# Kernel tuning notes

Measured on AMD Instinct MI355X. Metric: run time of the kernel, lower is better.

## Reference

```python
import math
import jax
import jax.numpy as jnp
from jax import lax
import numpy as np

D_MODEL = 1024
BATCH = 32
SEQ = 2048
DEPTH = 2

CTX_LEN = 256
GRID_W = 64

GLA_HEADS = 6
GLA_DK = 32
GLA_DV = 64
GLA_GATE_RANK = 16
GLA_TAU = 16.0
GLA_CHUNK = 64
NAT_HEADS = 4
NAT_DH = 64
NAT_WIN_R = 8
NAT_WIN_C = 16
RW_HEADS = 6
RW_DH = 64
RW_DECAY_RANK = 64
RW_A_RANK = 64
RW_GATE_RANK = 128
RW_GN_EPS = 64e-5
RW_DECAY_SCALE = math.exp(-0.5)

ROPE_BASE = 10000.0
LN_EPS = 1e-5

GLA_QK = GLA_HEADS * GLA_DK
GLA_V = GLA_HEADS * GLA_DV
NAT_W = NAT_HEADS * NAT_DH
RW_W = RW_HEADS * RW_DH
MIX_WIDTH = GLA_V + NAT_W + RW_W
FFN_HIDDEN = ((8 * D_MODEL + 3 * 256 - 1) // (3 * 256)) * 256

GLA_SIZES = (GLA_QK, GLA_QK, GLA_V, GLA_V, 2 * GLA_GATE_RANK)
NAT_SIZES = (NAT_W, NAT_W, NAT_W)
RW_SIZES = (RW_W, RW_W, RW_W, 2 * RW_DECAY_RANK, 2 * RW_A_RANK, RW_GATE_RANK)
GLA_COLS = 2 * GLA_QK + 2 * GLA_V + 2 * GLA_GATE_RANK
NAT_COLS = 3 * NAT_W
RW_COLS = 3 * RW_W + 2 * RW_DECAY_RANK + 2 * RW_A_RANK + RW_GATE_RANK
IN_COLS = GLA_COLS + NAT_COLS + RW_COLS


def split_cols(t, sizes):
    return jnp.split(t, [int(s) for s in np.cumsum(sizes)[:-1]], axis=-1)


def layer_norm(x, w, b):
    xf = x.astype(jnp.float32)
    mu = jnp.mean(xf, axis=-1, keepdims=True)
    var = jnp.mean(jnp.square(xf - mu), axis=-1, keepdims=True)
    return (xf - mu) * lax.rsqrt(var + LN_EPS) * w.astype(jnp.float32) + b.astype(jnp.float32)


def rms_norm(x, w):
    xf = x.astype(jnp.float32)
    return xf * lax.rsqrt(jnp.mean(jnp.square(xf), axis=-1, keepdims=True) + LN_EPS) * w.astype(jnp.float32)


def group_norm_heads(x, w, b):
    xf = x.astype(jnp.float32)
    mu = jnp.mean(xf, axis=-1, keepdims=True)
    var = jnp.mean(jnp.square(xf - mu), axis=-1, keepdims=True)
    y = (xf - mu) * lax.rsqrt(var + RW_GN_EPS)
    return y * w.reshape(RW_HEADS, RW_DH).astype(jnp.float32) + b.reshape(RW_HEADS, RW_DH).astype(jnp.float32)


def ada_modulation(cvec, w_mod, b_mod):
    m = jax.nn.silu(cvec) @ w_mod + b_mod
    return jnp.split(m, 6, axis=-1)


def axial_rope_tables(n_tok, dim):
    t = jnp.arange(n_tok, dtype=jnp.int32)
    row = (t // GRID_W).astype(jnp.float32)
    col = (t % GRID_W).astype(jnp.float32)
    n_freq = dim // 4
    inv = ROPE_BASE ** (-jnp.arange(n_freq, dtype=jnp.float32) / n_freq)
    ang = jnp.concatenate([row[:, None] * inv, col[:, None] * inv], axis=-1)
    return jnp.cos(ang), jnp.sin(ang)


def apply_rope(x, cos, sin):
    xf = x.astype(jnp.float32)
    x1, x2 = xf[..., 0::2], xf[..., 1::2]
    c, s = cos[:, None, :], sin[:, None, :]
    return jnp.stack([x1 * c - x2 * s, x1 * s + x2 * c], axis=-1).reshape(x.shape)


def gla_chunked(q, k, v, logd, s0, with_out=True):
    B, H, L, DK = q.shape
    DV = v.shape[-1]
    C = GLA_CHUNK
    N = L // C
    q, k, v = (t.astype(jnp.float32).reshape(B, H, N, C, t.shape[-1]) for t in (q, k, v))
    b = jnp.cumsum(logd.astype(jnp.float32).reshape(B, H, N, C, DK), axis=3)
    b_last = b[:, :, :, -1]
    chunk_kv = jnp.einsum('bhnck,bhncv->bhnkv', k * jnp.exp(b_last[:, :, :, None] - b), v)

    def step(S, inp):
        dec, kv = inp
        return dec[..., None] * S + kv, S

    s_final, s_start = lax.scan(step, s0, (jnp.moveaxis(jnp.exp(b_last), 2, 0), jnp.moveaxis(chunk_kv, 2, 0)))
    if not with_out:
        return None, s_final
    q_e = q * jnp.exp(b)
    k_e = k * jnp.exp(-b)
    lower = jnp.tril(jnp.ones((C, C), dtype=bool))
    att = jnp.where(lower, jnp.einsum('bhnik,bhnjk->bhnij', q_e, k_e), 0.0)
    o = (jnp.einsum('bhnij,bhnjv->bhniv', att, v)
         + jnp.einsum('bhnik,bhnkv->bhniv', q_e, jnp.moveaxis(s_start, 0, 2)))
    return o.reshape(B, H, L, DV), s_final


def gla_two_way(q, k, v, logd2, s0f, s0b, with_out=True):
    of, sf = gla_chunked(q, k, v, logd2[0], s0f, with_out)
    rev = lambda t: jnp.flip(t, axis=2)
    ob, sb = gla_chunked(rev(q), rev(k), rev(v), rev(logd2[1]), s0b, with_out)
    o = of + rev(ob) if with_out else None
    return o, sf, sb


def gla_group(parts_l, parts_c, gate_up, gate_b, norm_w, rope, ctx_out):
    def prep(parts, rope_tab):
        q, k, v, g, dn = parts
        B, L, _ = q.shape
        q = q.reshape(B, L, GLA_HEADS, GLA_DK)
        k = k.reshape(B, L, GLA_HEADS, GLA_DK)
        if rope_tab is not None:
            q = apply_rope(q, *rope_tab)
            k = apply_rope(k, *rope_tab)
        z = jnp.einsum('blgr,grk->gblk', dn.reshape(B, L, 2, GLA_GATE_RANK), gate_up) + gate_b[:, None, None, :]
        logd = jax.nn.log_sigmoid(z.astype(jnp.float32)) / GLA_TAU
        logd = logd.reshape(2, B, L, GLA_HEADS, GLA_DK).transpose(0, 1, 3, 2, 4)
        bhld = lambda t: jnp.swapaxes(t, 1, 2)
        return (bhld(q) * GLA_DK ** -0.5, bhld(k), bhld(v.reshape(B, L, GLA_HEADS, GLA_DV)), logd, g)

    def readout(o, g):
        o = jnp.swapaxes(o, 1, 2)
        B, L = o.shape[:2]
        gate = jax.nn.silu(g.reshape(B, L, GLA_HEADS, GLA_DV).astype(jnp.float32))
        return (rms_norm(o, norm_w) * gate).reshape(B, L, GLA_V)

    qc, kc, vc, dc, gc = prep(parts_c, None)
    s0 = jnp.zeros((qc.shape[0], GLA_HEADS, GLA_DK, GLA_DV), jnp.float32)
    oc, sf, sb = gla_two_way(qc, kc, vc, dc, s0, s0, ctx_out)
    ql, kl, vl, dl, gl = prep(parts_l, rope)
    ol, _, _ = gla_two_way(ql, kl, vl, dl, sf, sb)
    return readout(ol, gl), (readout(oc, gc) if ctx_out else None)


def nat_group(parts_l, parts_c, rpb, ctx_out):
    ql, kl, vl = (t.reshape(t.shape[0], t.shape[1], NAT_HEADS, NAT_DH) for t in parts_l)
    qc, kc, vc = (t.reshape(t.shape[0], t.shape[1], NAT_HEADS, NAT_DH) for t in parts_c)
    B, L = ql.shape[:2]
    R = L // GRID_W
    KR = min(NAT_WIN_R, R)
    KC = NAT_WIN_C
    scale = NAT_DH ** -0.5
    r_idx = jnp.arange(R)
    rows = jnp.clip(r_idx - KR // 2, 0, R - KR)[:, None] + jnp.arange(KR)[None, :]
    cq = jnp.arange(GRID_W)
    col0 = jnp.clip(cq - KC // 2, 0, GRID_W - KC)
    in_win = (cq[None, :] >= col0[:, None]) & (cq[None, :] < col0[:, None] + KC)
    dr = rows - r_idx[:, None] + NAT_WIN_R - 1
    dc = jnp.clip(cq[None, :] - cq[:, None], -(KC - 1), KC - 1) + KC - 1
    bias = rpb[:, dr][:, :, :, dc].transpose(0, 1, 3, 2, 4)

    qg = ql.reshape(B, R, GRID_W, NAT_HEADS, NAT_DH)
    kg = kl.reshape(B, R, GRID_W, NAT_HEADS, NAT_DH)[:, rows]
    vg = vl.reshape(B, R, GRID_W, NAT_HEADS, NAT_DH)[:, rows]
    s_loc = jnp.einsum('brqhd,brkwhd->bhrqkw', qg, kg).astype(jnp.float32) * scale + bias
    s_loc = jnp.where(in_win[:, None, :], s_loc, -jnp.inf)
    s_ctx = jnp.einsum('brqhd,bchd->bhrqc', qg, kc).astype(jnp.float32) * scale
    n_loc = KR * GRID_W
    s = jnp.concatenate([s_loc.reshape(B, NAT_HEADS, R, GRID_W, n_loc), s_ctx], axis=-1)
    p = jax.nn.softmax(s, axis=-1)
    p_loc = p[..., :n_loc].reshape(B, NAT_HEADS, R, GRID_W, KR, GRID_W)
    o = (jnp.einsum('bhrqkw,brkwhd->brqhd', p_loc, vg.astype(jnp.float32))
         + jnp.einsum('bhrqc,bchd->brqhd', p[..., n_loc:], vc.astype(jnp.float32)))
    out_l = o.reshape(B, L, NAT_W)
    if not ctx_out:
        return out_l, None
    sc = jnp.einsum('bihd,bjhd->bhij', qc, kc).astype(jnp.float32) * scale
    oc = jnp.einsum('bhij,bjhd->bihd', jax.nn.softmax(sc, axis=-1), vc.astype(jnp.float32))
    return out_l, oc.reshape(B, qc.shape[1], NAT_W)


def centred_shift(y, mu):
    pad = jnp.pad(y, ((0, 0), (1, 1), (0, 0)))
    return y + (0.5 * (pad[:, :-2] + pad[:, 2:]) - y) * mu


def rwkv7_scan(r, w, k, v, kk, a, s0):
    def step(S, inp):
        r_t, w_t, k_t, v_t, kk_t, a_t = inp
        sa = jnp.einsum('bhvk,bhk->bhv', S, -kk_t)
        S = (S * w_t[:, :, None, :] + sa[..., None] * (kk_t * a_t)[:, :, None, :]
             + v_t[..., None] * k_t[:, :, None, :])
        return S, jnp.einsum('bhvk,bhk->bhv', S, r_t)

    s_final, o = lax.scan(step, s0, tuple(jnp.moveaxis(t, 1, 0) for t in (r, w, k, v, kk, a)))
    return jnp.moveaxis(o, 0, 1), s_final


def rwkv_group(P_l, P_c, mu, w0, wd2, a0, wa2, wg2, k_k, k_a, r_k, gn_w, gn_b, ctx_out):
    def heads(t):
        return t.reshape(t.shape[:-1] + (RW_HEADS, RW_DH)).astype(jnp.float32)

    def prep(P):
        y = centred_shift(P, mu)
        r, k, v, dd, ad, gd = split_cols(y, RW_SIZES)
        B, L, _ = r.shape
        d = w0[:, None, None] + jnp.einsum('blgr,grc->gblc', jnp.tanh(dd.reshape(B, L, 2, RW_DECAY_RANK)), wd2)
        w = jnp.exp(-RW_DECAY_SCALE * jax.nn.sigmoid(d.astype(jnp.float32)))
        a = jax.nn.sigmoid((a0[:, None, None] + jnp.einsum('blgr,grc->gblc', ad.reshape(B, L, 2, RW_A_RANK), wa2)).astype(jnp.float32))
        g = jax.nn.sigmoid(gd) @ wg2
        kk = heads(k * k_k)
        kk = kk * lax.rsqrt(jnp.sum(kk * kk, axis=-1, keepdims=True) + 1e-12)
        kmod = k[None].astype(jnp.float32) * (1.0 + (a - 1.0) * k_a)
        return heads(r), heads(w), heads(kmod), heads(v), kk, heads(a), g

    def two_way(st, s0f, s0b):
        r, w, k, v, kk, a, _ = st
        of, sf = rwkv7_scan(r, w[0], k[0], v, kk, a[0], s0f)
        rev = lambda t: jnp.flip(t, axis=1)
        ob, sb = rwkv7_scan(rev(r), rev(w[1]), rev(k[1]), rev(v), rev(kk), rev(a[1]), s0b)
        return of + rev(ob), sf, sb

    def readout(o, st):
        r, _, k, v, _, _, g = st
        B, L = o.shape[:2]
# ... rest of the reference not shown
```

## Files before the change

### kernel.hip

```cpp
#include <hip/hip_runtime.h>
#include <hip/hip_cooperative_groups.h>
#include <cstdio>
#include <cstdint>
namespace cg = cooperative_groups;
namespace pg8 {
#define PG8_LAS __attribute__((address_space(3)))
typedef unsigned short bf16_t;
typedef short bf16x8 __attribute__((ext_vector_type(8)));
typedef float f32x4 __attribute__((ext_vector_type(4)));
typedef unsigned u32x4 __attribute__((ext_vector_type(4)));
constexpr int BM = 256, BK = 64, HALF = 128, HTB = HALF * BK * 2  , STAGE_BYTES = 8 * HTB, NXCD = 8, WGM = 8;

__host__ __device__ __forceinline__ int lds_byte(int r, int c) { const int st = (r >> 4) * 2 + (c >> 5), rr = r & 15, cc = c & 31, ob = rr * 64 + cc * 2; return st * 1024 + (ob ^ (((ob >> 9) & 1) << 5)); }
__host__ __device__ __forceinline__ void stage_rc(int b, int& R, int& C) { const int st = b / 1024, sb = b % 1024, swz = sb ^ (((sb >> 9) & 1) << 5); R = (st >> 1) * 16 + swz / 64; C = (st & 1) * 32 + (swz % 64) / 2; }
__host__ __device__ __forceinline__ int perm32(int rho) { const int n = rho >> 4, i = rho & 15; return 8 * (i >> 2) + 4 * n + (i & 3); }

struct Unit { int pm, pn; };
struct Gemm { const bf16_t* A; const bf16_t* Bt; int M, N, K; };

struct StaticOrder {
    int nM, nN, nwg, G, c;
    __host__ __device__ void init(int M, int N, int G_, int c_) { nM = M / BM; nN = N / BM; nwg = nM * nN; G = G_; c = c_; }
    __host__ __device__ bool next(int i, Unit& u) const {
        const long L = (long)i * G + c; if (L >= nwg) return false;
// ... 177 lines not shown
            PG8_LDB(B1, 0, 1); PG8_STAGE(PG8_SB(0, 0), b2, voffB);
            PG8_BAR; PG8_WAIT_L(0); PG8_MMA(0, 1, At, B1); PG8_BAR;
            PG8_LDA(At, 0, 1); PG8_STAGE(PG8_SA(0, 0), a2, voffA);
            PG8_BAR; PG8_WAIT_L(0); PG8_MMA(1, 0, At, B0); PG8_BAR; PG8_SCHED;
            PG8_STAGE(PG8_SB(0, 1), b2 + hstep, voffB);
            PG8_WAIT_V(6); PG8_BAR; PG8_MMA(1, 1, At, B1); PG8_BAR;
            PG8_LDB(B0, 1, 0); PG8_SCHED; PG8_LDA(At, 1, 0); PG8_STAGE(PG8_SA(0, 1), a2 + hstep, voffA);
            PG8_WAIT_L(8); PG8_BAR; PG8_WAIT_L(0); PG8_MMA(0, 0, At, B0); PG8_BAR; PG8_SCHED;
            PG8_LDB(B1, 1, 1); PG8_STAGE(PG8_SB(1, 0), b3, voffB);
            PG8_BAR; PG8_WAIT_L(0); PG8_MMA(0, 1, At, B1); PG8_BAR;
            PG8_LDA(At, 1, 1); PG8_STAGE(PG8_SA(1, 0), a3, voffA);
            PG8_BAR; PG8_WAIT_L(0); PG8_MMA(1, 0, At, B0); PG8_BAR; PG8_SCHED;
            PG8_STAGE(PG8_SB(1, 1), b3 + hstep, voffB);
            PG8_WAIT_V(6); PG8_BAR; PG8_MMA(1, 1, At, B1); PG8_BAR;
            }
        }
        if constexpr (ALIGN_EPI) { if (wr == 0) PG8_BAR; }
        if constexpr (!Epi::AFTER_DRAIN) { E(acc, cur, wr, wc, fr, fq); S.done(cur); }
        if (!has_next) break;
#pragma unroll
        for (int a = 0; a < 2; ++a)
#pragma unroll
            for (int b = 0; b < 2; ++b)
#pragma unroll
                for (int m = 0; m < 4; ++m)
#pragma unroll
                    for (int n = 0; n < 2; ++n) acc[a][b][m][n] = (f32x4){0.f, 0.f, 0.f, 0.f};
        cur = nxt; cA = nA; cB = nB; ++ui;
        if constexpr (ALIGN_EPI) { if (wr == 1) PG8_BAR; }
    }
    PG8_WAIT_V(0);
    if constexpr (!ALIGN_EPI) { if (wr == 0) PG8_BAR; }
    PG8_BAR;
    if constexpr (Epi::AFTER_DRAIN) { E.fused(acc, cur, wr, wc, fr, fq, lds, wid, lane); S.done(cur); }
#undef PG8_SA
#undef PG8_SB
#undef PG8_STAGE
#undef PG8_LDA
#undef PG8_LDB
#undef PG8_MMA
#undef PG8_WAIT_V
#undef PG8_WAIT_L
#undef PG8_BAR
#undef PG8_SCHED
}
}

#define DI __device__ __forceinline__
#define LAS __attribute__((address_space(3)))
using pg8::bf16_t; using pg8::bf16x8; using pg8::f32x4; using pg8::u32x4; using pg8::cvtpk; using pg8::sigm;
typedef float f32x2 __attribute__((ext_vector_type(2)));
typedef unsigned u32x2 __attribute__((ext_vector_type(2)));

#ifndef NAT_IN
#define NAT_IN 46
#endif
#ifndef MIXMASK
#define MIXMASK 3
#endif
#ifndef ROLEMASK
#define ROLEMASK 15
#endif
#ifndef PHMASK
#define PHMASK 0xffff
#endif
constexpr int NTHR = 512, NWAVE = 8, LDS_BYTES = 147456;
constexpr int D = 1024, NB = 32, SL = 2048, CL = 256, ML = NB * SL, MC = NB * CL, MT = ML + MC;
constexpr int INC = 3488, PLD = 3584, FH = 2816, LOLD = 1920;
constexpr int C_NQ = 0, C_NK = 256, C_NV = 512;
constexpr int C_GQ = 768, C_GK = 960, C_GV = 1152, C_GG = 1536, C_GDN = 1920;
constexpr int C_RW = 1952;
constexpr size_t OFF_WIN = 0, OFF_WOUT = 7340032, OFF_W13 = 9437184, OFF_W2 = 20971520, OFF_BT2 = 26738688, WLB = 28311552;
constexpr size_t WS_MOD = 2 * WLB, WS_ROPE = WS_MOD + 1622016, WS_BON = WS_ROPE + 262144, WS_VT = WS_BON + 3538944, WS_AY = WS_VT + 37748736,
                 WS_PB = WS_AY + 150994944, WS_LO = WS_PB + 528482304, WS_BAR = WS_LO + 283115520, WS_END = WS_BAR + 16384;

struct Params { const float* in[29]; float* out; unsigned char* ws; };
enum { I_X = 0, I_C, I_CTX, I_CCTX, I_WMOD, I_BMOD, I_WIN, I_GUP, I_GB, I_GNW, I_RPB, I_MU, I_W0, I_WD2, I_A0, I_WA2, I_WG2, I_KK, I_KA, I_RK, I_GNWT, I_GNB,
       I_WOUT, I_LN1W, I_LN1B, I_W13, I_W2, I_LN2W, I_LN2B };

DI const float* pin(const Params& p, int i) { asm volatile("" : "+s"(i)); return p.in[i]; }
DI float bf2f(bf16_t h) { return __uint_as_float(((unsigned)h) << 16); }
DI float bflo(unsigned u) { return __uint_as_float(u << 16); }
DI float bfhi(unsigned u) { return __uint_as_float(u & 0xffff0000u); }
DI bf16_t f2bf(float f) { return (bf16_t)(cvtpk(f, 0.f) & 0xffffu); }
DI float shx(float v, int m, int lane) { return __int_as_float(__builtin_amdgcn_ds_bpermute((lane ^ m) << 2, __float_as_int(v))); }
#define DPPF(v, ctrl) __int_as_float(__builtin_amdgcn_mov_dpp(__float_as_int(v), (ctrl), 0xf, 0xf, true))
DI float sum4(float v) { v += DPPF(v, 0xB1); v += DPPF(v, 0x4E); return v; }
DI float sum8(float v) { v = sum4(v); v += DPPF(v, 0x141); return v; }
DI float sum16(float v) { v = sum8(v); v += DPPF(v, 0x140); return v; }
DI float x16_sum(float x) { const auto r = __builtin_amdgcn_permlane16_swap(__float_as_uint(x), __float_as_uint(x), false, false); return __uint_as_float(r[0]) + __uint_as_float(r[1]); }
DI float x32_sum(float x) { const auto r = __builtin_amdgcn_permlane32_swap(__float_as_uint(x), __float_as_uint(x), false, false); return __uint_as_float(r[0]) + __uint_as_float(r[1]); }
DI float x16_max(float x) { const auto r = __builtin_amdgcn_permlane16_swap(__float_as_uint(x), __float_as_uint(x), false, false); return fmaxf(__uint_as_float(r[0]), __uint_as_float(r[1])); }
DI float x32_max(float x) { const auto r = __builtin_amdgcn_permlane32_swap(__float_as_uint(x), __float_as_uint(x), false, false); return fmaxf(__uint_as_float(r[0]), __uint_as_float(r[1])); }
DI float wave_sum(float v, int) { return x32_sum(x16_sum(sum16(v))); }
DI void cvt8(const u32x4 u, float* o) { o[0] = bflo(u.x); o[1] = bfhi(u.x); o[2] = bflo(u.y); o[3] = bfhi(u.y); o[4] = bflo(u.z); o[5] = bfhi(u.z); o[6] = bflo(u.w); o[7] = bfhi(u.w); }
DI void load8(const bf16_t* p, float* o) { const u32x4 u = *(const u32x4*)p; o[0] = bflo(u.x); o[1] = bfhi(u.x); o[2] = bflo(u.y); o[3] = bfhi(u.y); o[4] = bflo(u.z); o[5] = bfhi(u.z); o[6] = bflo(u.w); o[7] = bfhi(u.w); }
DI void load16(const bf16_t* p, float (&o)[16]) { load8(p, &o[0]); load8(p + 8, &o[8]); }
DI void shift16(const bf16_t* prow, bool hasm, bool hasp, const float* mu, float (&y)[16]) {
    float c0[16], cm[16], cp[16];
    load16(prow, c0);
    if (hasm) load16(prow - PLD, cm); else {
#pragma unroll
        for (int j = 0; j < 16; ++j) cm[j] = 0.f; }
    if (hasp) load16(prow + PLD, cp); else {
#pragma unroll
        for (int j = 0; j < 16; ++j) cp[j] = 0.f; }
// ... 195 lines not shown
    const bf16_t* kbase = PB + (size_t)l15 * PLD + C_NK + h * 64 + 8 * g;
    const float* rp = pin(p, I_RPB) + (size_t)((l * 4 + h) * 15) * 31;
    NatPair ring[4];
    int iti = 0, ikr = 0, icj = 0;
#define NAT_ISSUE(slot) do { __builtin_amdgcn_sched_barrier(0); _Pragma("unroll") for (int e = 0; e < 2; ++e) { int tk, keyrow; f32x4 bs = (f32x4){0.f, 0.f, 0.f, 0.f}; \
        if (iti < nloc) { const int ct = ct_lo + icj; tk = (rs + ikr) * 64 + 16 * ct; keyrow = b * SL + tk; const float* rpr = rp + (rs + ikr - r + 7) * 31; \
            _Pragma("unroll") for (int rg = 0; rg < 4; ++rg) { const int kc = 16 * ct + 4 * g + rg; const bool vis = (kc >= cs) && (kc < cs + 16); const float bv = rpr[min(max(kc - qc + 15, 0), 30)]; bs[rg] = vis ? bv : -1e30f; } \
            if (++icj == nct) { icj = 0; ++ikr; } } \
        else { const int j = (iti - nloc) * 16; tk = SL + j; keyrow = ML + b * CL + j; } \
        ++iti; ring[slot].bias[e] = (u32x2){cvtpk(bs[0], bs[1]), cvtpk(bs[2], bs[3])}; \
        const bf16_t* kp = kbase + (size_t)keyrow * PLD; ring[slot].k[e][0] = *(const bf16x8*)kp; ring[slot].k[e][1] = *(const bf16x8*)(kp + 32); \
        _Pragma("unroll") for (int dt = 0; dt < 4; ++dt) ring[slot].v[dt][e] = *(const u32x2*)(vt + (size_t)(tk >> 4) * 1024 + dt * 256); } __builtin_amdgcn_sched_barrier(0); } while (0)
#pragma unroll
    for (int j = 0; j < 4; ++j) NAT_ISSUE(j);
    for (int pi0 = 0; pi0 < npairs; pi0 += 4) {
#pragma unroll
        for (int j = 0; j < 4; ++j) {
            const int pi = pi0 + j;
            f32x4 s[2];
#pragma unroll
            for (int e = 0; e < 2; ++e) {
                f32x4 a = (f32x4){0.f, 0.f, 0.f, 0.f};
                a = MFMA16(ring[j].k[e][0], qf0, a); a = MFMA16(ring[j].k[e][1], qf1, a);
                const u32x2 bb = ring[j].bias[e];
                s[e] = a * 0.125f + (f32x4){bflo(bb.x), bfhi(bb.x), bflo(bb.y), bfhi(bb.y)};
            }
            float tmax = fmaxf(fmaxf(fmaxf(s[0][0], s[0][1]), fmaxf(s[0][2], s[0][3])), fmaxf(fmaxf(s[1][0], s[1][1]), fmaxf(s[1][2], s[1][3])));
            tmax = x32_max(x16_max(tmax));
            const float mn = fmaxf(m, tmax), corr = __expf(m - mn); m = mn;
            float pv[8]; float ps = 0.f;
#pragma unroll
            for (int i = 0; i < 8; ++i) { const float sv = s[i >> 2][i & 3]; pv[i] = sv > -1e29f ? __expf(sv - mn) : 0.f; ps += pv[i]; }
            lsum = lsum * corr + ps;
            u32x4 pk; pk.x = cvtpk(pv[0], pv[1]); pk.y = cvtpk(pv[2], pv[3]); pk.z = cvtpk(pv[4], pv[5]); pk.w = cvtpk(pv[6], pv[7]);
            const bf16x8 pf = __builtin_bit_cast(bf16x8, pk);
#pragma unroll
            for (int dt = 0; dt < 4; ++dt) {
                u32x4 vv; vv.x = ring[j].v[dt][0].x; vv.y = ring[j].v[dt][0].y; vv.z = ring[j].v[dt][1].x; vv.w = ring[j].v[dt][1].y;
                oacc[dt] = oacc[dt] * corr;
                oacc[dt] = MFMA16(__builtin_bit_cast(bf16x8, vv), pf, oacc[dt]);
            }
            if (pi + 4 < npairs) NAT_ISSUE(j);
        }
    }
#undef NAT_ISSUE
    lsum = x32_sum(x16_sum(lsum));
    const float inv = 1.0f / lsum;
    bf16_t* yp = AY + (size_t)qrow * D + 768 + h * 64 + 4 * g;
#pragma unroll
    for (int dt = 0; dt < 4; ++dt) { u32x2 o; o.x = cvtpk(oacc[dt][0] * inv, oacc[dt][1] * inv); o.y = cvtpk(oacc[dt][2] * inv, oacc[dt][3] * inv); *(u32x2*)(yp + 16 * dt) = o; }
}

constexpr int RW_STEP = 384, RW_BUF = 16 * RW_STEP, GL_STEP = 160, GL_BUF = 16 * GL_STEP, NCHUNK = (CL + SL) / 16;
struct RwRaw { u32x4 d[3][3][2]; u32x4 lo[4]; };
DI void rwkv_load(const Params& p, int item, int c, RwRaw& R, int lane) {
    const int g = item & 1, h = (item >> 1) % 6, b = item / 12;
    const int ti = lane >> 2, cg = lane & 3;
    int row, ts, Ls; step_row(16 * c + ti, g, b, row, ts, Ls);
    const int rm = ts > 0 ? row - 1 : row, rp = ts < Ls - 1 ? row + 1 : row;
    const bf16_t* PB = (const bf16_t*)(p.ws + WS_PB) + C_RW + h * 64 + 16 * cg;
    const bf16_t* p0 = PB + (size_t)row * PLD; const bf16_t* pm = PB + (size_t)rm * PLD; const bf16_t* pp = PB + (size_t)rp * PLD;
#pragma unroll
    for (int a = 0; a < 3; ++a)
#pragma unroll
        for (int hf = 0; hf < 2; ++hf) { R.d[a][0][hf] = *(const u32x4*)(pm + a * 384 + 8 * hf); R.d[a][1][hf] = *(const u32x4*)(p0 + a * 384 + 8 * hf); R.d[a][2][hf] = *(const u32x4*)(pp + a * 384 + 8 * hf); }
    const bf16_t* lo = (const bf16_t*)(p.ws + WS_LO) + (size_t)row * LOLD + (g * 6 + h) * 128 + 16 * cg;
    R.lo[0] = *(const u32x4*)lo; R.lo[1] = *(const u32x4*)(lo + 8); R.lo[2] = *(const u32x4*)(lo + 64); R.lo[3] = *(const u32x4*)(lo + 72);
}
DI void rwkv_compute(const Params& p, int item, int c, const RwRaw& R, LAS float* buf, const LAS float* CST, int lane) {
    const int g = item & 1, h = (item >> 1) % 6, b = item / 12;
    const int ti = lane >> 2, cg = lane & 3;
    int row, ts, Ls; step_row(16 * c + ti, g, b, row, ts, Ls);
    const float mm = ts > 0 ? 0.5f : 0.f, mp = ts < Ls - 1 ? 0.5f : 0.f;
    float y[3][16];
#pragma unroll
    for (int a = 0; a < 3; ++a) {
        float c0[16], cm[16], cp[16];
        cvt8(R.d[a][0][0], &cm[0]); cvt8(R.d[a][0][1], &cm[8]); cvt8(R.d[a][1][0], &c0[0]); cvt8(R.d[a][1][1], &c0[8]); cvt8(R.d[a][2][0], &cp[0]); cvt8(R.d[a][2][1], &cp[8]);
#pragma unroll
        for (int j4 = 0; j4 < 4; ++j4) { const f32x4 mu = *(const LAS f32x4*)(CST + a * 64 + 16 * cg + 4 * j4);
#pragma unroll
            for (int jj = 0; jj < 4; ++jj) { const int j = 4 * j4 + jj; y[a][j] = c0[j] + ((mm * cm[j] + mp * cp[j]) - c0[j]) * mu[jj]; } }
    }
    float lw[16], a[16];
    cvt8(R.lo[0], &lw[0]); cvt8(R.lo[1], &lw[8]); cvt8(R.lo[2], &a[0]); cvt8(R.lo[3], &a[8]);
    float kkv[16]; float ss = 0.f;
#pragma unroll
    for (int j4 = 0; j4 < 4; ++j4) { const f32x4 kc = *(const LAS f32x4*)(CST + 3 * 64 + 16 * cg + 4 * j4);
#pragma unroll
        for (int jj = 0; jj < 4; ++jj) { const int j = 4 * j4 + jj; kkv[j] = y[1][j] * kc[jj]; ss += kkv[j] * kkv[j]; } }
    ss = sum4(ss);
    const float inv = rsqrtf(ss + 1e-12f);
    float bon = 0.f;
    LAS float* o = buf + ti * RW_STEP + 16 * cg;
#pragma unroll
    for (int j4 = 0; j4 < 4; ++j4) {
        const f32x4 kac = *(const LAS f32x4*)(CST + 4 * 64 + 16 * cg + 4 * j4), rkc = *(const LAS f32x4*)(CST + 5 * 64 + 16 * cg + 4 * j4);
        f32x4 w4, b4, km4, r4, kk4, v4;
#pragma unroll
        for (int jj = 0; jj < 4; ++jj) { const int j = 4 * j4 + jj;
            const float kkn = kkv[j] * inv, aj = a[j];
            const float km = y[1][j] * (1.f + (aj - 1.f) * kac[jj]);
            w4[jj] = __expf(-lw[j]); b4[jj] = kkn * aj; km4[jj] = km; r4[jj] = y[0][j]; kk4[jj] = kkn; v4[jj] = y[2][j];
            bon += y[0][j] * km * rkc[jj]; }
        *(LAS f32x4*)(o + 0 * 64 + 4 * j4) = w4; *(LAS f32x4*)(o + 1 * 64 + 4 * j4) = b4; *(LAS f32x4*)(o + 2 * 64 + 4 * j4) = km4;
        *(LAS f32x4*)(o + 3 * 64 + 4 * j4) = r4; *(LAS f32x4*)(o + 4 * 64 + 4 * j4) = kk4; *(LAS f32x4*)(o + 5 * 64 + 4 * j4) = v4;
    }
    bon = sum4(bon);
    if (cg == 0) ((float*)(p.ws + WS_BON))[(size_t)row * 12 + g * 6 + h] = bon;
}
DI float xhalf_sum(float x) {
    const auto r = __builtin_amdgcn_permlane32_swap(__float_as_uint(x), __float_as_uint(x), false, false);
    return __uint_as_float(r[0]) + __uint_as_float(r[1]);
}
DI void rwkv_scan_chunk(const Params& p, int item, int c, const LAS float* buf, f32x2 (&S)[16], int lane, int hf, bool dry) {
    const int g = item & 1, h = (item >> 1) % 6, b = item / 12;
    float* LOf = (float*)(p.ws + WS_LO);
    const int kh = lane >> 5, rowi = 32 * hf + (lane & 31);
    const LAS float* bk = buf + 32 * kh;
    f32x4 KK[8];
#pragma unroll
    for (int i = 0; i < 8; ++i) KK[i] = *(const LAS f32x4*)(bk + 256 + 4 * i);
    float vv = buf[320 + rowi];
    for (int st = 0; st < 16; ++st) {
        const LAS float* W = bk + st * RW_STEP;
        const LAS float* Wn = bk + (st < 15 ? st + 1 : st) * RW_STEP;
        f32x4 U[2][8];
#pragma unroll
        for (int j = 0; j < 2; ++j) { U[0][4 * j] = *(const LAS f32x4*)(W + 4 * j); U[0][4 * j + 1] = *(const LAS f32x4*)(W + 64 + 4 * j); U[0][4 * j + 2] = *(const LAS f32x4*)(W + 128 + 4 * j); U[0][4 * j + 3] = *(const LAS f32x4*)(W + 192 + 4 * j); }
        f32x2 sacc[4];
#pragma unroll
        for (int i = 0; i < 4; ++i) sacc[i] = (f32x2){0.f, 0.f};
#pragma unroll
        for (int i = 0; i < 8; ++i) { sacc[(2 * i) & 3] += S[2 * i] * (f32x2){KK[i][0], KK[i][1]}; sacc[(2 * i + 1) & 3] += S[2 * i + 1] * (f32x2){KK[i][2], KK[i][3]}; }
        const f32x2 st2 = (sacc[0] + sacc[1]) + (sacc[2] + sacc[3]);
        const float sa = -xhalf_sum(st2[0] + st2[1]);
        const f32x2 sa2 = (f32x2){sa, sa}, vv2 = (f32x2){vv, vv};
        f32x2 oacc[4];
#pragma unroll
        for (int i = 0; i < 4; ++i) oacc[i] = (f32x2){0.f, 0.f};
        asm volatile("" : "+v"(oacc[0]), "+v"(oacc[1]) :: "memory");
#pragma unroll
        for (int gi = 0; gi < 4; ++gi) {
            const int cu = gi & 1, nx = cu ^ 1;
            if (gi < 3) {
#pragma unroll
                for (int j = 0; j < 2; ++j) { const int i = 2 * (gi + 1) + j; U[nx][4 * j] = *(const LAS f32x4*)(W + 4 * i); U[nx][4 * j + 1] = *(const LAS f32x4*)(W + 64 + 4 * i);
                    U[nx][4 * j + 2] = *(const LAS f32x4*)(W + 128 + 4 * i); U[nx][4 * j + 3] = *(const LAS f32x4*)(W + 192 + 4 * i); }
            }
            if (gi >= 2) {
#pragma unroll
                for (int j = 0; j < 4; ++j) KK[4 * (gi - 2) + j] = *(const LAS f32x4*)(Wn + 256 + 4 * (4 * (gi - 2) + j));
            }
#pragma unroll
            for (int j = 0; j < 2; ++j) { const int i = 2 * gi + j; const f32x4 w4 = U[cu][4 * j], b4 = U[cu][4 * j + 1], km4 = U[cu][4 * j + 2], r4 = U[cu][4 * j + 3];
                f32x2 t0 = vv2 * (f32x2){km4[0], km4[1]}; t0 = sa2 * (f32x2){b4[0], b4[1]} + t0; S[2 * i] = S[2 * i] * (f32x2){w4[0], w4[1]} + t0;
                f32x2 t1 = vv2 * (f32x2){km4[2], km4[3]}; t1 = sa2 * (f32x2){b4[2], b4[3]} + t1; S[2 * i + 1] = S[2 * i + 1] * (f32x2){w4[2], w4[3]} + t1;
                oacc[(2 * i) & 3] += S[2 * i] * (f32x2){r4[0], r4[1]}; oacc[(2 * i + 1) & 3] += S[2 * i + 1] * (f32x2){r4[2], r4[3]}; }
            asm volatile("" : "+v"(oacc[0]), "+v"(oacc[1]), "+v"(oacc[2]), "+v"(oacc[3]) :: "memory");
        }
        vv = buf[(st < 15 ? st + 1 : st) * RW_STEP + 320 + rowi];
        const f32x2 o2 = (oacc[0] + oacc[1]) + (oacc[2] + oacc[3]);
        const float ov = xhalf_sum(o2[0] + o2[1]);
        int row, ts, Ls; step_row(16 * c + st, g, b, row, ts, Ls);
        if (kh == 0 && (!dry || ov == 1.2345e37f)) LOf[(size_t)row * (LOLD / 2) + (g * 6 + h) * 64 + rowi] = ov;
    }
}
struct GlRaw { u32x4 q, k, v[2], dn[2]; f32x4 rt[2]; };
DI void gla_load(const Params& p, int item, int c, GlRaw& R, int lane) {
    const int g = item & 1, h = (item >> 1) % 6, b = item / 12;
    const int ti = lane >> 2, cg = lane & 3;
    int row, ts, Ls; step_row(16 * c + ti, g, b, row, ts, Ls);
    const bf16_t* pr = (const bf16_t*)(p.ws + WS_PB) + (size_t)row * PLD;
    R.q = *(const u32x4*)(pr + C_GQ + h * 32 + 8 * cg); R.k = *(const u32x4*)(pr + C_GK + h * 32 + 8 * cg);
    R.v[0] = *(const u32x4*)(pr + C_GV + h * 64 + 16 * cg); R.v[1] = *(const u32x4*)(pr + C_GV + h * 64 + 16 * cg + 8);
    R.dn[0] = *(const u32x4*)(pr + C_GDN + 16 * g); R.dn[1] = *(const u32x4*)(pr + C_GDN + 16 * g + 8);
    const float* rt = (const float*)(p.ws + WS_ROPE) + (size_t)((Ls == SL ? ts : 0) * 16 + 4 * cg) * 2;
    R.rt[0] = *(const f32x4*)rt; R.rt[1] = *(const f32x4*)(rt + 4);
}
DI void gla_compute(const Params& p, int item, int c, const GlRaw& R, LAS float* buf, const LAS float* GU, int lane) {
    const int g = item & 1, b = item / 12;
    const int ti = lane >> 2, cg = lane & 3;
    int row, ts, Ls; step_row(16 * c + ti, g, b, row, ts, Ls);
    float q[8], k[8], v[16], dn[16];
    cvt8(R.q, q); cvt8(R.k, k); cvt8(R.v[0], &v[0]); cvt8(R.v[1], &v[8]); cvt8(R.dn[0], &dn[0]); cvt8(R.dn[1], &dn[8]);
    float al[8];
    {
        f32x4 z0 = *(const LAS f32x4*)(GU + 512 + 8 * cg), z1 = *(const LAS f32x4*)(GU + 512 + 8 * cg + 4);
#pragma unroll
        for (int rr = 0; rr < 16; ++rr) {
            if ((rr & 3) == 0) asm volatile("" : "+v"(z0), "+v"(z1) :: "memory");
            const f32x4 g0 = *(const LAS f32x4*)(GU + rr * 32 + 8 * cg), g1 = *(const LAS f32x4*)(GU + rr * 32 + 8 * cg + 4);
            z0 = z0 + g0 * dn[rr]; z1 = z1 + g1 * dn[rr]; }
#pragma unroll
        for (int j = 0; j < 8; ++j) { const float z = j < 4 ? z0[j & 3] : z1[j & 3];
            const float ls = fminf(z, 0.f) - __logf(1.f + __expf(-fabsf(z)));
            al[j] = __expf(ls * 0.0625f); }
    }
    if (Ls == SL) {
#pragma unroll
        for (int jj = 0; jj < 4; ++jj) { const float cc = R.rt[jj >> 1][2 * (jj & 1)], sn = R.rt[jj >> 1][2 * (jj & 1) + 1];
            const float q1 = q[2 * jj], q2 = q[2 * jj + 1]; q[2 * jj] = q1 * cc - q2 * sn; q[2 * jj + 1] = q1 * sn + q2 * cc;
            const float k1 = k[2 * jj], k2 = k[2 * jj + 1]; k[2 * jj] = k1 * cc - k2 * sn; k[2 * jj + 1] = k1 * sn + k2 * cc; }
    }
    LAS float* o = buf + ti * GL_STEP;
#pragma unroll
    for (int j4 = 0; j4 < 2; ++j4) {
        *(LAS f32x4*)(o + 8 * cg + 4 * j4) = (f32x4){al[4 * j4], al[4 * j4 + 1], al[4 * j4 + 2], al[4 * j4 + 3]};
        *(LAS f32x4*)(o + 32 + 8 * cg + 4 * j4) = (f32x4){k[4 * j4], k[4 * j4 + 1], k[4 * j4 + 2], k[4 * j4 + 3]};
        *(LAS f32x4*)(o + 64 + 8 * cg + 4 * j4) = (f32x4){q[4 * j4], q[4 * j4 + 1], q[4 * j4 + 2], q[4 * j4 + 3]} * 0.17677669529663687f; }
#pragma unroll
    for (int j4 = 0; j4 < 4; ++j4) *(LAS f32x4*)(o + 96 + 16 * cg + 4 * j4) = (f32x4){v[4 * j4], v[4 * j4 + 1], v[4 * j4 + 2], v[4 * j4 + 3]};
}
DI void gla_scan_chunk(const Params& p, int item, int c, const LAS float* buf, f32x2 (&S)[16], int lane, bool dry = false) {
    const int g = item & 1, h = (item >> 1) % 6, b = item / 12;
    bf16_t* AY = (bf16_t*)(p.ws + WS_AY);
    f32x4 U[2][12];
#pragma unroll
    for (int j = 0; j < 4; ++j) { U[0][3 * j] = ((const LAS f32x4*)buf)[j]; U[0][3 * j + 1] = ((const LAS f32x4*)buf)[8 + j]; U[0][3 * j + 2] = ((const LAS f32x4*)buf)[16 + j]; }
    float vv = buf[96 + lane];
    for (int st = 0; st < 16; ++st) {
        const LAS f32x4* W = (const LAS f32x4*)(buf + st * GL_STEP);
        const LAS float* bn = buf + (st < 15 ? st + 1 : st) * GL_STEP;
        const LAS f32x4* Wn = (const LAS f32x4*)bn;
        const f32x2 vv2 = (f32x2){vv, vv};
        f32x2 oacc[4];
#pragma unroll
        for (int i = 0; i < 4; ++i) oacc[i] = (f32x2){0.f, 0.f};
#pragma unroll
        for (int gi = 0; gi < 2; ++gi) {
            const int cu = gi, nx = gi ^ 1;
#pragma unroll
            for (int j = 0; j < 4; ++j) { const LAS f32x4* Wx = gi == 0 ? W : Wn; const int i = gi == 0 ? 4 + j : j;
                U[nx][3 * j] = Wx[i]; U[nx][3 * j + 1] = Wx[8 + i]; U[nx][3 * j + 2] = Wx[16 + i]; }
            if (gi == 1) vv = bn[96 + lane];
#pragma unroll
            for (int j = 0; j < 4; ++j) { const int i = 4 * gi + j; const f32x4 a4 = U[cu][3 * j], k4 = U[cu][3 * j + 1], q4 = U[cu][3 * j + 2];
                S[2 * i] = S[2 * i] * (f32x2){a4[0], a4[1]} + vv2 * (f32x2){k4[0], k4[1]}; S[2 * i + 1] = S[2 * i + 1] * (f32x2){a4[2], a4[3]} + vv2 * (f32x2){k4[2], k4[3]};
                oacc[(2 * i) & 3] += S[2 * i] * (f32x2){q4[0], q4[1]}; oacc[(2 * i + 1) & 3] += S[2 * i + 1] * (f32x2){q4[2], q4[3]}; }
            asm volatile("" : "+v"(oacc[0]), "+v"(oacc[1]), "+v"(oacc[2]), "+v"(oacc[3]) :: "memory");
        }
        const f32x2 o2 = (oacc[0] + oacc[1]) + (oacc[2] + oacc[3]);
        int row, ts, Ls; step_row(16 * c + st, g, b, row, ts, Ls);
        { const float ov = o2[0] + o2[1]; if (!dry || ov == 1.2345e37f) AY[(size_t)row * D + g * 384 + h * 64 + lane] = f2bf(ov); }
    }
}
DI void lds_wait_ge(volatile LAS unsigned* f, unsigned v) { while (*f < v) __builtin_amdgcn_s_sleep(1); }
DI void scan_unit_rw(const Params& p, int l, int su, LAS unsigned char* lds, int tid, int lane, int wave, bool dry, int nat_lo, int nat_hi, int nat_stride, int nnat) {
    LAS float* RWB = (LAS float*)lds; LAS float* CSB = (LAS float*)(lds + 143616);
    volatile LAS unsigned* FLG = (volatile LAS unsigned*)(lds + 146688);
    __syncthreads();
    for (int i = tid; i < 2 * 384; i += NTHR) { const int sl = i / 384, r = i % 384, a = r >> 6, ch = r & 63; const int it = 2 * su + sl, hh = (it >> 1) % 6;
        float v;
        if (a < 3) v = pin(p, I_MU)[(size_t)l * 1536 + a * 384 + hh * 64 + ch];
        else v = (a == 3 ? pin(p, I_KK) : (a == 4 ? pin(p, I_KA) : pin(p, I_RK)))[(size_t)l * 384 + hh * 64 + ch];
        CSB[i] = v; }
    if (tid < 8) FLG[tid] = 0u;
    __syncthreads();
    if (wave < 4) {
        asm volatile("" : "+v"(lane));
        const int slot = wave >> 1, hf = wave & 1, item = 2 * su + slot;
        f32x2 S[16];
#pragma unroll
        for (int i = 0; i < 16; ++i) S[i] = (f32x2){0.f, 0.f};
        for (int c = 0; c < NCHUNK; ++c) {
            lds_wait_ge(FLG + slot, (unsigned)(c + 1));
            asm volatile("" ::: "memory");
            rwkv_scan_chunk(p, item, c, RWB + (slot * 2 + (c & 1)) * RW_BUF, S, lane, hf, dry);
            asm volatile("s_waitcnt lgkmcnt(0)" ::: "memory");
            FLG[2 + slot * 2 + hf] = (unsigned)(c + 1);
        }
    } else if (wave < 6) {
        asm volatile("" : "+v"(lane));
        const int slot = wave & 1, item = 2 * su + slot;
        RwRaw R; rwkv_load(p, item, 0, R, lane);
        for (int c = 0; c < NCHUNK; ++c) {
            if (c >= 2) { lds_wait_ge(FLG + 2 + slot * 2, (unsigned)(c - 1)); lds_wait_ge(FLG + 3 + slot * 2, (unsigned)(c - 1)); }
            asm volatile("" ::: "memory");
            rwkv_compute(p, item, c, R, RWB + (slot * 2 + (c & 1)) * RW_BUF, CSB + slot * 384, lane);
            if (c + 1 < NCHUNK) rwkv_load(p, item, c + 1, R, lane);
            asm volatile("s_waitcnt lgkmcnt(0)" ::: "memory");
            FLG[slot] = (unsigned)(c + 1);
        }
    } else {
        asm volatile("" : "+v"(lane));
        for (int id = nat_lo + su * 2 + (wave - 6); id < nat_hi; id += nat_stride) { if (id < nnat) nat_unit(p, l, id, false, lane); else nat_unit(p, l, id - nnat, true, lane); }
    }
}
DI void scan_unit_gl(const Params& p, int l, int gu, LAS unsigned char* lds, int tid, int lane, int wave, bool dry) {
    LAS float* GLB = (LAS float*)lds; LAS float* GUB = (LAS float*)(lds + 122880);
    __syncthreads();
    for (int i = tid; i < 6 * 544; i += NTHR) { const int sl = i / 544, r = i % 544; const int it = 6 * gu + sl, gg = it & 1, hh = (it >> 1) % 6;
        GUB[i] = r < 512 ? pin(p, I_GUP)[((size_t)(l * 2 + gg) * 16 + (r >> 5)) * 192 + hh * 32 + (r & 31)] : pin(p, I_GB)[(size_t)(l * 2 + gg) * 192 + hh * 32 + (r - 512)]; }
    __syncthreads();
    if (wave < 6) {
        asm volatile("" : "+v"(lane));
        const int item = 6 * gu + wave;
        f32x2 Sg[16];
// ... 168 lines not shown
            const pg8::EpiAny E{mode, pg8::EpiStoreBf16{eO, PLD}, pg8::EpiLora{eO, pin(p, I_W0) + (size_t)l * 768, pin(p, I_A0) + (size_t)l * 768},
                                pg8::EpiRes{ex, exc, p.out, TC, modl, gofs}, pg8::EpiSwiglu{eO}};
            pg8::StaticOrder S; S.init(g.M, g.N, G, bx);
#if defined(PROBE_GEMM)
            int nrep = (st == 0 || st == 2 || st == 7) ? 2 : 1; asm volatile("" : "+s"(nrep));
#pragma unroll 1
            for (int rep = 0; rep < nrep; ++rep) { pg8::gemm_phase<pg8::EpiAny, pg8::StaticOrder, true, true>(lds, g, S, E, tid); __syncthreads(); }
#else
            pg8::gemm_phase<pg8::EpiAny, pg8::StaticOrder, true, true>(lds, g, S, E, tid);
#endif
        }
#ifndef ONLYGEMM
        else if (step == 0) phase_prologue(p, lds, tid, lane, wave);
        else if (step == 1) phase_modulate0(p, lane, wave);
        else if (st == 1) phase_prep(p, l, lds, lane, wave);
#if defined(PROBE_MIX)
        else if (st == 3) { int nrep = 2; asm volatile("" : "+s"(nrep));
#pragma unroll 1
            for (int rep = 0; rep < nrep; ++rep) { phase_mixers(p, l, lds, tid, lane, wave, rep + 1 < nrep, rep + 1 < nrep ? PROBE_MIX : 3); __syncthreads(); grid_sync_probe(); } }
#else
        else if (st == 3) phase_mixers(p, l, lds, tid, lane, wave);
#endif
        else if (st == 4) phase_readout(p, l, Mff, lane, wave, dry);
        else if (st == 6) phase_ln(p, lane, wave, Mff, pin(p, I_LN1W) + l * 1024, pin(p, I_LN1B) + l * 1024, modl, 3 * 1024, 4 * 1024, true, true, dry);
        else {
            if (l == 0) phase_ln(p, lane, wave, MT, pin(p, I_LN2W), pin(p, I_LN2B), MOD + (size_t)33 * 6144, 0, 1024, true, true, dry);
            else phase_ln(p, lane, wave, ML, pin(p, I_LN2W) + 1024, pin(p, I_LN2B) + 1024, modl, 0, 1024, true, false, dry);
        }
#endif
    }
}
#ifdef MULTI_LAUNCH
template <int STEP> __global__ void __launch_bounds__(NTHR, 2) k_step(Params p) {
    extern __shared__ __attribute__((aligned(16))) unsigned char smem[];
    const int tid = threadIdx.x, lane = tid & 63, wave = __builtin_amdgcn_readfirstlane(tid >> 6);
    run_step(p, STEP, (LAS unsigned char*)smem, tid, lane, wave);
}
template <int STEP> static void launch_steps(const Params& p, int grid, hipStream_t stream) {
    static bool attr_done = false;
    if (!attr_done) { (void)hipFuncSetAttribute((const void*)k_step<STEP>, hipFuncAttributeMaxDynamicSharedMemorySize, LDS_BYTES); attr_done = true; }
    hipLaunchKernelGGL(k_step<STEP>, dim3(grid), dim3(NTHR), LDS_BYTES, stream, p);
    if constexpr (STEP + 1 < 22) launch_steps<STEP + 1>(p, grid, stream);
}
#else
__global__ void __launch_bounds__(NTHR, 2) hybrid_fwd(Params p) {
    extern __shared__ __attribute__((aligned(16))) unsigned char smem[];
    LAS unsigned char* lds = (LAS unsigned char*)smem;
    cg::grid_group grid = cg::this_grid();
    const int wave0 = __builtin_amdgcn_readfirstlane((int)threadIdx.x >> 6);
    volatile LAS unsigned* MISC = (volatile LAS unsigned*)(lds + LDS_BYTES - 64);
#if defined(PROBE_REPEAT) || defined(PROBE_DRY)
    bool repeated = false;
#endif
#pragma unroll 1
    for (int step = 0; step < 22; ++step) {
        unsigned msk = ~0u; int wave_ = wave0;
        asm volatile("" : "+s"(msk), "+s"(wave_));
        const int lane_ = (int)__builtin_amdgcn_mbcnt_hi(msk, __builtin_amdgcn_mbcnt_lo(msk, 0u));
        const int tid_ = wave_ * 64 + lane_;
        const int stepu = __builtin_amdgcn_readfirstlane(step);
#if defined(PROBE_DRY)
        const int sd_ = stepu < 2 ? -1 : (stepu - 2) % 10; const bool wantdry = ((PROBE_DRY & 1) && (sd_ == 6 || sd_ == 9)) || ((PROBE_DRY & 2) && sd_ == 4);
        run_step(p, stepu, lds, tid_, lane_, wave_, wantdry && !repeated);
#else
        run_step(p, stepu, lds, tid_, lane_, wave_);
#endif
        XcdBarrier bar; bar.bar = (unsigned*)(p.ws + WS_BAR); bar.x = xb_xcc_id(); bar.st = MISC;
        if (stepu == 0) {
            if (tid_ < 2) MISC[tid_] = 0u;
            if (tid_ == 0) (void)xb_add(&bar.bar[XB_XCNT(bar.x)], 1u);
            grid.sync();
        } else if (stepu != 21) xcd_barrier(bar, tid_);
#if defined(PROBE_DRY)
        if (wantdry && !repeated) { repeated = true; --step; } else repeated = false;
#endif
#if defined(PROBE_REPEAT)
        { const int st_ = step < 2 ? -1 : (step - 2) % 10; const bool rep_ok = ((PROBE_REPEAT & 1) && (st_ == 0 || st_ == 2 || st_ == 7)) || ((PROBE_REPEAT & 2) && st_ == 1) || ((PROBE_REPEAT & 4) && step == 0) || ((PROBE_REPEAT & 8) && step == 1);
          if (rep_ok && !repeated) { repeated = true; --step; } else repeated = false; }
#endif
    }
}
#endif

extern "C" void kernel_launch(void* const* d_in, const int* in_sizes, int n_in, void* d_out, int out_size, void* d_ws, size_t ws_size, hipStream_t stream) {
    static int grid = 0;
    if (grid == 0) {
        int dev = 0, cus = 0, per_cu = 0;
        if (n_in != 29 || ws_size < WS_END) { fprintf(stderr, "kernel_launch: unexpected n_in %d / ws_size %zu (need %zu)\n", n_in, ws_size, (size_t)WS_END); }
        hipGetDevice(&dev);
        hipDeviceGetAttribute(&cus, hipDeviceAttributeMultiprocessorCount, dev);
#ifndef MULTI_LAUNCH
        if (hipFuncSetAttribute((const void*)hybrid_fwd, hipFuncAttributeMaxDynamicSharedMemorySize, LDS_BYTES) != hipSuccess) fprintf(stderr, "kernel_launch: hipFuncSetAttribute failed\n");
        if (hipOccupancyMaxActiveBlocksPerMultiprocessor(&per_cu, (const void*)hybrid_fwd, NTHR, LDS_BYTES) != hipSuccess || per_cu < 1) { fprintf(stderr, "kernel_launch: occupancy query gave %d\n", per_cu); per_cu = 1; }
#endif
        (void)hipGetLastError();
        grid = cus > 0 ? cus : 256;
    }
    Params p{};
    for (int i = 0; i < 29; ++i) p.in[i] = (const float*)d_in[i];
    p.out = (float*)d_out; p.ws = (unsigned char*)d_ws;
#ifdef MULTI_LAUNCH
    launch_steps<0>(p, grid, stream);
#else
    (void)hipMemsetAsync((unsigned char*)d_ws + WS_BAR, 0, 16384, stream);
    void* args[] = {&p};
    hipError_t e = hipLaunchCooperativeKernel((const void*)hybrid_fwd, dim3(grid), dim3(NTHR), args, LDS_BYTES, stream);
    if (e != hipSuccess) fprintf(stderr, "kernel_launch: cooperative launch failed: %s (grid %d)\n", hipGetErrorString(e), grid);
#endif
}
```

Measured before the change: 8.811 ms.

## Rescale RWKV and GLA chunk scans by cumulative decay to drop per-step multiplies

Computes an intra-chunk prefix sum of log-decays with lane permutes, then pre-scales keys, queries and receptances by exp(±prefix). The serial scan loop can then drop its per-step state-times-decay multiply, and the state is rescaled once at the end of each 16-step chunk. This shortens the latency-bound recurrence at the cost of extra exps and bpermutes in the parallel prepare phase. Large cumulative decays could overflow or underflow in exp. A guard is also added so the barrier counter is incremented only once.

```diff
diff --git a/kernel.hip b/kernel.hip
--- a/kernel.hip
+++ b/kernel.hip
@@ -253,6 +253,9 @@
 typedef float f32x2 __attribute__((ext_vector_type(2)));
 typedef unsigned u32x2 __attribute__((ext_vector_type(2)));
 
+#ifndef SCALED_SCAN
+#define SCALED_SCAN 1
+#endif
 #ifndef NAT_IN
 #define NAT_IN 46
 #endif
@@ -554,6 +557,11 @@
 }
 
 constexpr int RW_STEP = 384, RW_BUF = 16 * RW_STEP, GL_STEP = 160, GL_BUF = 16 * GL_STEP, NCHUNK = (CL + SL) / 16;
+DI float chunk_prefix(float x, int lane) {
+#pragma unroll
+    for (int d = 1; d < 16; d <<= 1) { const float t = __int_as_float(__builtin_amdgcn_ds_bpermute(((lane - 4 * d) & 63) << 2, __float_as_int(x))); x += (lane >> 2) >= d ? t : 0.f; }
+    return x;
+}
 struct RwRaw { u32x4 d[3][3][2]; u32x4 lo[4]; };
 DI void rwkv_load(const Params& p, int item, int c, RwRaw& R, int lane) {
     const int g = item & 1, h = (item >> 1) % 6, b = item / 12;
@@ -595,6 +603,11 @@
     const float inv = rsqrtf(ss + 1e-12f);
     float bon = 0.f;
     LAS float* o = buf + ti * RW_STEP + 16 * cg;
+#if SCALED_SCAN
+    float P[16];
+#pragma unroll
+    for (int j = 0; j < 16; ++j) P[j] = chunk_prefix(lw[j], lane);
+#endif
 #pragma unroll
     for (int j4 = 0; j4 < 4; ++j4) {
         const f32x4 kac = *(const LAS f32x4*)(CST + 4 * 64 + 16 * cg + 4 * j4), rkc = *(const LAS f32x4*)(CST + 5 * 64 + 16 * cg + 4 * j4);
@@ -603,7 +616,12 @@
         for (int jj = 0; jj < 4; ++jj) { const int j = 4 * j4 + jj;
             const float kkn = kkv[j] * inv, aj = a[j];
             const float km = y[1][j] * (1.f + (aj - 1.f) * kac[jj]);
+#if SCALED_SCAN
+            const float eP = __expf(P[j]), eN = __expf(-P[j]), eX = __expf(lw[j] - P[j]);
+            w4[jj] = eN; b4[jj] = kkn * aj * eP; km4[jj] = km * eP; r4[jj] = y[0][j] * eN; kk4[jj] = kkn * eX; v4[jj] = y[2][j];
+#else
             w4[jj] = __expf(-lw[j]); b4[jj] = kkn * aj; km4[jj] = km; r4[jj] = y[0][j]; kk4[jj] = kkn; v4[jj] = y[2][j];
+#endif
             bon += y[0][j] * km * rkc[jj]; }
         *(LAS f32x4*)(o + 0 * 64 + 4 * j4) = w4; *(LAS f32x4*)(o + 1 * 64 + 4 * j4) = b4; *(LAS f32x4*)(o + 2 * 64 + 4 * j4) = km4;
         *(LAS f32x4*)(o + 3 * 64 + 4 * j4) = r4; *(LAS f32x4*)(o + 4 * 64 + 4 * j4) = kk4; *(LAS f32x4*)(o + 5 * 64 + 4 * j4) = v4;
@@ -656,8 +674,14 @@
             }
 #pragma unroll
             for (int j = 0; j < 2; ++j) { const int i = 2 * gi + j; const f32x4 w4 = U[cu][4 * j], b4 = U[cu][4 * j + 1], km4 = U[cu][4 * j + 2], r4 = U[cu][4 * j + 3];
+#if SCALED_SCAN
+                S[2 * i] = vv2 * (f32x2){km4[0], km4[1]} + S[2 * i]; S[2 * i] = sa2 * (f32x2){b4[0], b4[1]} + S[2 * i];
+                S[2 * i + 1] = vv2 * (f32x2){km4[2], km4[3]} + S[2 * i + 1]; S[2 * i + 1] = sa2 * (f32x2){b4[2], b4[3]} + S[2 * i + 1];
+                (void)w4;
+#else
                 f32x2 t0 = vv2 * (f32x2){km4[0], km4[1]}; t0 = sa2 * (f32x2){b4[0], b4[1]} + t0; S[2 * i] = S[2 * i] * (f32x2){w4[0], w4[1]} + t0;
                 f32x2 t1 = vv2 * (f32x2){km4[2], km4[3]}; t1 = sa2 * (f32x2){b4[2], b4[3]} + t1; S[2 * i + 1] = S[2 * i + 1] * (f32x2){w4[2], w4[3]} + t1;
+#endif
                 oacc[(2 * i) & 3] += S[2 * i] * (f32x2){r4[0], r4[1]}; oacc[(2 * i + 1) & 3] += S[2 * i + 1] * (f32x2){r4[2], r4[3]}; }
             asm volatile("" : "+v"(oacc[0]), "+v"(oacc[1]), "+v"(oacc[2]), "+v"(oacc[3]) :: "memory");
         }
@@ -667,6 +691,11 @@
         int row, ts, Ls; step_row(16 * c + st, g, b, row, ts, Ls);
         if (kh == 0 && (!dry || ov == 1.2345e37f)) LOf[(size_t)row * (LOLD / 2) + (g * 6 + h) * 64 + rowi] = ov;
     }
+#if SCALED_SCAN
+#pragma unroll
+    for (int i = 0; i < 8; ++i) { const f32x4 w4 = *(const LAS f32x4*)(bk + 15 * RW_STEP + 4 * i);
+        S[2 * i] = S[2 * i] * (f32x2){w4[0], w4[1]}; S[2 * i + 1] = S[2 * i + 1] * (f32x2){w4[2], w4[3]}; }
+#endif
 }
 struct GlRaw { u32x4 q, k, v[2], dn[2]; f32x4 rt[2]; };
 DI void gla_load(const Params& p, int item, int c, GlRaw& R, int lane) {
@@ -697,7 +726,11 @@
 #pragma unroll
         for (int j = 0; j < 8; ++j) { const float z = j < 4 ? z0[j & 3] : z1[j & 3];
             const float ls = fminf(z, 0.f) - __logf(1.f + __expf(-fabsf(z)));
+#if SCALED_SCAN
+            al[j] = chunk_prefix(ls * 0.0625f, lane); }
+#else
             al[j] = __expf(ls * 0.0625f); }
+#endif
     }
     if (Ls == SL) {
 #pragma unroll
@@ -706,6 +739,10 @@
             const float k1 = k[2 * jj], k2 = k[2 * jj + 1]; k[2 * jj] = k1 * cc - k2 * sn; k[2 * jj + 1] = k1 * sn + k2 * cc; }
     }
     LAS float* o = buf + ti * GL_STEP;
+#if SCALED_SCAN
+#pragma unroll
+    for (int j = 0; j < 8; ++j) { const float eB = __expf(al[j]), eI = __expf(-al[j]); k[j] *= eI; q[j] *= eB; al[j] = eB; }
+#endif
 #pragma unroll
     for (int j4 = 0; j4 < 2; ++j4) {
         *(LAS f32x4*)(o + 8 * cg + 4 * j4) = (f32x4){al[4 * j4], al[4 * j4 + 1], al[4 * j4 + 2], al[4 * j4 + 3]};
@@ -738,7 +775,11 @@
             if (gi == 1) vv = bn[96 + lane];
 #pragma unroll
             for (int j = 0; j < 4; ++j) { const int i = 4 * gi + j; const f32x4 a4 = U[cu][3 * j], k4 = U[cu][3 * j + 1], q4 = U[cu][3 * j + 2];
+#if SCALED_SCAN
+                S[2 * i] = vv2 * (f32x2){k4[0], k4[1]} + S[2 * i]; S[2 * i + 1] = vv2 * (f32x2){k4[2], k4[3]} + S[2 * i + 1]; (void)a4;
+#else
                 S[2 * i] = S[2 * i] * (f32x2){a4[0], a4[1]} + vv2 * (f32x2){k4[0], k4[1]}; S[2 * i + 1] = S[2 * i + 1] * (f32x2){a4[2], a4[3]} + vv2 * (f32x2){k4[2], k4[3]};
+#endif
                 oacc[(2 * i) & 3] += S[2 * i] * (f32x2){q4[0], q4[1]}; oacc[(2 * i + 1) & 3] += S[2 * i + 1] * (f32x2){q4[2], q4[3]}; }
             asm volatile("" : "+v"(oacc[0]), "+v"(oacc[1]), "+v"(oacc[2]), "+v"(oacc[3]) :: "memory");
         }
@@ -746,6 +787,11 @@
         int row, ts, Ls; step_row(16 * c + st, g, b, row, ts, Ls);
         { const float ov = o2[0] + o2[1]; if (!dry || ov == 1.2345e37f) AY[(size_t)row * D + g * 384 + h * 64 + lane] = f2bf(ov); }
     }
+#if SCALED_SCAN
+#pragma unroll
+    for (int i = 0; i < 8; ++i) { const f32x4 b4 = ((const LAS f32x4*)(buf + 15 * GL_STEP))[i];
+        S[2 * i] = S[2 * i] * (f32x2){b4[0], b4[1]}; S[2 * i + 1] = S[2 * i + 1] * (f32x2){b4[2], b4[3]}; }
+#endif
 }
 DI void lds_wait_ge(volatile LAS unsigned* f, unsigned v) { while (*f < v) __builtin_amdgcn_s_sleep(1); }
 DI void scan_unit_rw(const Params& p, int l, int su, LAS unsigned char* lds, int tid, int lane, int wave, bool dry, int nat_lo, int nat_hi, int nat_stride, int nnat) {
@@ -1020,6 +1066,7 @@
 #if defined(PROBE_REPEAT) || defined(PROBE_DRY)
     bool repeated = false;
 #endif
+    bool setup_done = false;
 #pragma unroll 1
     for (int step = 0; step < 22; ++step) {
         unsigned msk = ~0u; int wave_ = wave0;
@@ -1036,7 +1083,8 @@
         XcdBarrier bar; bar.bar = (unsigned*)(p.ws + WS_BAR); bar.x = xb_xcc_id(); bar.st = MISC;
         if (stepu == 0) {
             if (tid_ < 2) MISC[tid_] = 0u;
-            if (tid_ == 0) (void)xb_add(&bar.bar[XB_XCNT(bar.x)], 1u);
+            if (tid_ == 0 && !setup_done) (void)xb_add(&bar.bar[XB_XCNT(bar.x)], 1u);
+            setup_done = true;
             grid.sync();
         } else if (stepu != 21) xcd_barrier(bar, tid_);
 #if defined(PROBE_DRY)
```

Measured after the change: 8.663 ms. No clear change (-1.7%).
